# Kernel optimization log

Hardware: AMD Instinct MI355X
Metric: run time of the kernel (lower is better)

The kernel has to match this reference:

```python
"""Hybrid streaming-encoder trunk: 4 layers, YOCO-style dual path.

Layers 0..N_A-1 (mixer A): macaron half SwiGLU -> [chunked gMLP spatial gating | 4-head memory
cross-attention] -> macaron half SwiGLU.
The stream after the last A layer (including its second half-FFN) is normalised once and projected
once into the shared stick-breaking K/V, used by every B layer.
Layers N_A..DEPTH-1 (mixer B): macaron half SwiGLU -> [stick-breaking attention over the shared
K/V | 4-head memory cross-attention] -> macaron half SwiGLU.
Each token-mixing sub-layer uses one combined input projection whose columns are split among its
head groups, and one output projection over the concatenated group outputs.
Final RMSNorm.

Inputs : x (BATCH, SEQ, D_MODEL) float32, mem (BATCH, N_MEM, D_MODEL) float32, plus weights.
Output : (BATCH, SEQ, D_MODEL).
"""
import jax, jax.numpy as jnp
from jax import lax
import numpy as np

D_MODEL = 1024
BATCH = 2
SEQ = 8192
DEPTH = 4

CHUNK = 64
N_A = DEPTH // 2
N_B = DEPTH - N_A
N_MEM = 256
MEM_HEADS = 4
MEM_HEAD_DIM = D_MODEL // 16
MEM_W = MEM_HEADS * MEM_HEAD_DIM
GM_W = D_MODEL - MEM_W
GM_GROUPS = 6
GM_GC = GM_W // GM_GROUPS
GM_CHUNK = 128
SB_W = D_MODEL - MEM_W
SB_HEAD_DIM = 64
SB_HEADS = SB_W // SB_HEAD_DIM
SB_BLOCK = 128
D_FF = 2816
EPS = 1e-6


def rms_norm(x, g):
    xf = x.astype(jnp.float32)
    r = lax.rsqrt(jnp.mean(xf * xf, axis=-1, keepdims=True) + EPS)
    return (xf * r).astype(x.dtype) * g


def half_swiglu(x, g, w_gate, w_up, w_down):
    h = rms_norm(x, g)
    return (jax.nn.silu(h @ w_gate) * (h @ w_up)) @ w_down


def memory_attention(q, mem_kv):
    b, s, _ = q.shape
    k, v = jnp.split(mem_kv, 2, axis=-1)
    q = q.reshape(b, s, MEM_HEADS, MEM_HEAD_DIM)
    k = k.reshape(b, N_MEM, MEM_HEADS, MEM_HEAD_DIM)
    v = v.reshape(b, N_MEM, MEM_HEADS, MEM_HEAD_DIM)
    scores = jnp.einsum('bshd,bmhd->bhsm', q, k).astype(jnp.float32) * (MEM_HEAD_DIM ** -0.5)
    p = jax.nn.softmax(scores, axis=-1).astype(v.dtype)
    return jnp.einsum('bhsm,bmhd->bshd', p, v).reshape(b, s, MEM_W)


def gmlp_chunk_mask():
    pos = np.arange(GM_CHUNK)
    return jnp.asarray((pos[None, :] // CHUNK) <= (pos[:, None] // CHUNK))


def gmlp_spatial_gating(u, v, v_gain, w_s, b_s):
    b, s, _ = u.shape
    v = rms_norm(v, v_gain)
    vb = v.reshape(b, s // GM_CHUNK, GM_CHUNK, GM_GROUPS, GM_GC)
    w = jnp.where(gmlp_chunk_mask()[None], w_s, 0.0).astype(v.dtype)
    mixed = jnp.einsum('gts,bnsgc->bntgc', w, vb) + b_s.T[None, None, :, :, None]
    return u * mixed.reshape(b, s, GM_W)


def stick_breaking_attention(q, k, v):
    b, s, h, d = q.shape
    nblk = s // SB_BLOCK
    qb = q.reshape(b, nblk, SB_BLOCK, h, d).transpose(1, 0, 2, 3, 4)
    starts = jnp.arange(nblk, dtype=jnp.int32) * SB_BLOCK
    key_pos = jnp.arange(s, dtype=jnp.int32)
    scale = d ** -0.5

    def block(args):
        qi, start = args
        z = jnp.einsum('bqhd,bkhd->bhqk', qi, k).astype(jnp.float32) * scale
        qpos = start + jnp.arange(SB_BLOCK, dtype=jnp.int32)
        causal = key_pos[None, :] < qpos[:, None]
        log_beta = jax.nn.log_sigmoid(z)
        log_one_minus = jnp.where(causal, jax.nn.log_sigmoid(-z), 0.0)
        suffix = lax.cumsum(log_one_minus, axis=3, reverse=True) - log_one_minus
        a = jnp.where(causal, jnp.exp(log_beta + suffix), 0.0).astype(v.dtype)
        return jnp.einsum('bhqk,bkhd->bqhd', a, v)

    out = lax.map(block, (qb, starts))
    return out.transpose(1, 0, 2, 3, 4).reshape(b, s, h * d)


def setup_inputs(seed: int = 0) -> dict:
    key = jax.random.key(seed)
    ks = iter(jax.random.split(key, 32))
    f32 = jnp.float32

    def w(shape, fan_in):
        return jax.random.normal(next(ks), shape, f32) * (fan_in ** -0.5)

    def gain(shape):
        return 1.0 + 0.02 * jax.random.normal(next(ks), shape, f32)

    return {
        "x": jax.random.normal(next(ks), (BATCH, SEQ, D_MODEL), f32),
        "mem": jax.random.normal(next(ks), (BATCH, N_MEM, D_MODEL), f32),
        "ffn1_norm": gain((DEPTH, D_MODEL)),
        "ffn1_w_gate": w((DEPTH, D_MODEL, D_FF), D_MODEL),
        "ffn1_w_up": w((DEPTH, D_MODEL, D_FF), D_MODEL),
        "ffn1_w_down": w((DEPTH, D_FF, D_MODEL), D_FF),
        "mix_norm": gain((DEPTH, D_MODEL)),
        "ffn2_norm": gain((DEPTH, D_MODEL)),
        "ffn2_w_gate": w((DEPTH, D_MODEL, D_FF), D_MODEL),
        "ffn2_w_up": w((DEPTH, D_MODEL, D_FF), D_MODEL),
        "ffn2_w_down": w((DEPTH, D_FF, D_MODEL), D_FF),
        "mem_norm": gain((D_MODEL,)),
        "w_mem_kv": w((DEPTH, D_MODEL, 2 * MEM_W), D_MODEL),
        "a_w_in": w((N_A, D_MODEL, 2 * GM_W + MEM_W), D_MODEL),
        "a_v_norm": gain((N_A, GM_W)),
        "a_w_spatial": w((N_A, GM_GROUPS, GM_CHUNK, GM_CHUNK), GM_CHUNK),
        "a_b_spatial": gain((N_A, GM_GROUPS, GM_CHUNK)),
        "a_w_out": w((N_A, GM_W + MEM_W, D_MODEL), GM_W + MEM_W),
        "kv_norm": gain((D_MODEL,)),
        "w_kv": w((D_MODEL, 2 * SB_W), D_MODEL),
        "b_w_in": w((N_B, D_MODEL, SB_W + MEM_W), D_MODEL),
        "b_w_out": w((N_B, SB_W + MEM_W, D_MODEL), SB_W + MEM_W),
        "final_norm": gain((D_MODEL,)),
    }


def reference(x, mem, ffn1_norm, ffn1_w_gate, ffn1_w_up, ffn1_w_down, mix_norm,
              ffn2_norm, ffn2_w_gate, ffn2_w_up, ffn2_w_down, mem_norm, w_mem_kv,
              a_w_in, a_v_norm, a_w_spatial, a_b_spatial, a_w_out,
              kv_norm, w_kv, b_w_in, b_w_out, final_norm):
    b, s, _ = x.shape
    mem_h = rms_norm(mem, mem_norm)
    shared_k = shared_v = None
    for l in range(DEPTH):
        if l == N_A:
            kv = rms_norm(x, kv_norm) @ w_kv
            shared_k, shared_v = jnp.split(kv, 2, axis=-1)
            shared_k = shared_k.reshape(b, s, SB_HEADS, SB_HEAD_DIM)
            shared_v = shared_v.reshape(b, s, SB_HEADS, SB_HEAD_DIM)

        x = x + 0.5 * half_swiglu(x, ffn1_norm[l], ffn1_w_gate[l], ffn1_w_up[l], ffn1_w_down[l])

        h = rms_norm(x, mix_norm[l])
        mem_kv = mem_h @ w_mem_kv[l]
        if l < N_A:
            i = l
            proj = h @ a_w_in[i]
            uv = jax.nn.gelu(proj[..., :2 * GM_W])
            u, v = uv[..., :GM_W], uv[..., GM_W:]
            q_mem = proj[..., 2 * GM_W:]
            y_tok = gmlp_spatial_gating(u, v, a_v_norm[i], a_w_spatial[i], a_b_spatial[i])
            y = jnp.concatenate([y_tok, memory_attention(q_mem, mem_kv)], axis=-1)
            x = x + y @ a_w_out[i]
        else:
            j = l - N_A
            proj = h @ b_w_in[j]
            q_sb = proj[..., :SB_W].reshape(b, s, SB_HEADS, SB_HEAD_DIM)
            q_mem = proj[..., SB_W:]
            y_tok = stick_breaking_attention(q_sb, shared_k, shared_v)
            y = jnp.concatenate([y_tok, memory_attention(q_mem, mem_kv)], axis=-1)
            x = x + y @ b_w_out[j]

        x = x + 0.5 * half_swiglu(x, ffn2_norm[l], ffn2_w_gate[l], ffn2_w_up[l], ffn2_w_down[l])
    return rms_norm(x, final_norm)
```

## Files before the change

### kernel.hip

```cpp
#include <hip/hip_runtime.h>
#include <hip/hip_cooperative_groups.h>
#include <cstdio>
#include <cstdint>
namespace cg = cooperative_groups;
__device__ __forceinline__ int lane_id_opaque() { int l = __builtin_amdgcn_mbcnt_hi(~0u, __builtin_amdgcn_mbcnt_lo(~0u, 0u)); asm volatile("" : "+v"(l)); return l; }
namespace pg8 {
#define PG8_LAS __attribute__((address_space(3)))
typedef unsigned short bf16_t;
typedef short bf16x8 __attribute__((ext_vector_type(8)));
typedef float f32x4 __attribute__((ext_vector_type(4)));
typedef unsigned u32x4 __attribute__((ext_vector_type(4)));
constexpr int BM = 256, BK = 64, HALF = 128, HTB = HALF * BK * 2  , STAGE_BYTES = 8 * HTB, NXCD = 8, WGM = 8;

__host__ __device__ __forceinline__ int lds_byte(int r, int c) { const int st = (r >> 4) * 2 + (c >> 5), rr = r & 15, cc = c & 31, ob = rr * 64 + cc * 2; return st * 1024 + (ob ^ (((ob >> 9) & 1) << 5)); }
__host__ __device__ __forceinline__ void stage_rc(int b, int& R, int& C) { const int st = b / 1024, sb = b % 1024, swz = sb ^ (((sb >> 9) & 1) << 5); R = (st >> 1) * 16 + swz / 64; C = (st & 1) * 32 + (swz % 64) / 2; }
__host__ __device__ __forceinline__ int perm32(int rho) { const int n = rho >> 4, i = rho & 15; return 8 * (i >> 2) + 4 * n + (i & 3); }

struct Unit { int pm, pn, ord; };
struct Gemm { const bf16_t* A; const bf16_t* Bt; int M, N, K; };

struct StaticOrder {
    int nM, nN, nwg, G, c;
    __host__ __device__ void init(int M, int N, int G_, int c_) { nM = M / BM; nN = N / BM; nwg = nM * nN; G = G_; c = c_; }
    __host__ __device__ bool next(int i, Unit& u) const {
// ... 293 lines not shown
                const int row = row0 + ai * 128 + m * 16, b = row >> 13, s = row & 8191;
                const float rr = rtab[u.ord * 256 + (row & 255)];
                float ss = 0.f;
#pragma unroll
                for (int bj = 0; bj < 2; ++bj) {
                    float v[8];
#pragma unroll
                    for (int n = 0; n < 2; ++n)
#pragma unroll
                        for (int j = 0; j < 4; ++j) v[4 * n + j] = acc[ai][bj][m][n][j] * rr;
                    if (u.pn < 6) {
#pragma unroll
                        for (int e = 0; e < 8; ++e) v[e] = gelu_tanh_f(v[e]);
                    }
                    if (u.pn < 3) {
                        u32x4 w; w.x = pk2(v[0], v[1]); w.y = pk2(v[2], v[3]); w.z = pk2(v[4], v[5]); w.w = pk2(v[6], v[7]);
                        *(u32x4*)(U + (size_t)row * 768 + u.pn * 256 + bj * 128 + cw) = w;
                    } else if (u.pn < 6) {
                        const int cv = (u.pn - 3) * 256 + bj * 128 + cw;
                        bf16_t* vp = VTA + (((size_t)b * (SEQ / 128) + (s >> 7)) * 768 + cv) * 128 + (s & 127);
#pragma unroll
                        for (int e = 0; e < 8; e += 2) { ss += v[e] * v[e] + v[e + 1] * v[e + 1]; const unsigned p = pk2(v[e], v[e + 1]); vp[e * 128] = (bf16_t)(p & 0xffffu); vp[(e + 1) * 128] = (bf16_t)(p >> 16); }
                    } else {
                        u32x4 w; w.x = pk2(v[0], v[1]); w.y = pk2(v[2], v[3]); w.z = pk2(v[4], v[5]); w.w = pk2(v[6], v[7]);
                        *(u32x4*)(QM + (size_t)row * 256 + bj * 128 + cw) = w;
                    }
                }
                if (u.pn >= 3 && u.pn < 6) { ss += __shfl_xor(ss, 16); ss += __shfl_xor(ss, 32); if (fq == 0) sq_add(vsq + row, ss); }
            }
    }
};
struct EpiProjB {
    static constexpr bool PERM = true, AFTER_DRAIN = false;
    bf16_t* P; const LAS float* rtab;
    __device__ __forceinline__ void operator()(const f32x4 (&acc)[2][2][4][2], const Unit& u, int wr, int wc, int fr_in, int fq_in) const {
        int fr = fr_in, fq = fq_in; asm volatile("" : "+v"(fr), "+v"(fq));
        const int row0 = u.pm * 256 + wr * 64 + fr, col0 = u.pn * 256 + wc * 32 + 8 * fq;
#pragma unroll
        for (int ai = 0; ai < 2; ++ai)
#pragma unroll
            for (int m = 0; m < 4; ++m) {
                const int row = row0 + ai * 128 + m * 16;
                const float rr = rtab[u.ord * 256 + (row & 255)];
#pragma unroll
                for (int bj = 0; bj < 2; ++bj) {
                    const f32x4 v0 = acc[ai][bj][m][0] * rr, v1 = acc[ai][bj][m][1] * rr;
                    u32x4 w; w.x = pk2(v0[0], v0[1]); w.y = pk2(v0[2], v0[3]); w.z = pk2(v1[0], v1[1]); w.w = pk2(v1[2], v1[3]);
                    *(u32x4*)(P + (size_t)row * DM + col0 + bj * 128) = w;
                }
            }
    }
};
struct EpiMemKV {
    static constexpr bool PERM = true, AFTER_DRAIN = false;
    bf16_t* KM; bf16_t* VMT; const sq_t* memsq;
    __device__ __forceinline__ void operator()(const f32x4 (&acc)[2][2][4][2], const Unit& u, int wr, int wc, int fr_in, int fq_in) const {
        int fr = fr_in, fq = fq_in; asm volatile("" : "+v"(fr), "+v"(fq));
        const int row0 = u.pm * 256 + wr * 64 + fr;
#pragma unroll
        for (int ai = 0; ai < 2; ++ai)
#pragma unroll
            for (int m = 0; m < 4; ++m) {
                const int row = row0 + ai * 128 + m * 16, b = row >> 8, key = row & 255;
                const float rr = __builtin_amdgcn_rsqf(sq_read(memsq + row) * (1.f / 1024.f) + EPS);
#pragma unroll
                for (int bj = 0; bj < 2; ++bj) {
                    const int c = u.pn * 256 + bj * 128 + wc * 32 + 8 * fq, l = c >> 9, cc = c & 511;
                    float v[8];
#pragma unroll
                    for (int n = 0; n < 2; ++n)
#pragma unroll
                        for (int j = 0; j < 4; ++j) v[4 * n + j] = acc[ai][bj][m][n][j] * rr;
                    if (cc < 256) {
                        const int head = cc >> 6, d = cc & 63;
                        u32x4 w; w.x = pk2(v[0], v[1]); w.y = pk2(v[2], v[3]); w.z = pk2(v[4], v[5]); w.w = pk2(v[6], v[7]);
                        *(u32x4*)(KM + ((size_t)((l * 2 + b) * 4 + head) * 256 + key) * 64 + d) = w;
                    } else {
                        const int cv = cc - 256, head = cv >> 6, d = cv & 63;
                        bf16_t* vp = VMT + (((size_t)((l * 2 + b) * 4 + head) * 4 + (key >> 6)) * 64 + d) * 64 + (key & 63);
#pragma unroll
                        for (int e = 0; e < 8; e += 2) { const unsigned p = pk2(v[e], v[e + 1]); vp[e * 64] = (bf16_t)(p & 0xffffu); vp[(e + 1) * 64] = (bf16_t)(p >> 16); }
                    }
                }
            }
    }
};


__device__ __forceinline__ void tile_load(const bf16_t* __restrict__ g, size_t gstride, u32x4 (&r)[8], int lane) {
    const bf16_t* p = g + (size_t)(lane >> 3) * gstride + 8 * (lane & 7);
#pragma unroll
    for (int i = 0; i < 8; ++i) r[i] = *(const u32x4*)(p + (size_t)(8 * i) * gstride);
}
__device__ __forceinline__ void tile_store(LAS unsigned char* t, const u32x4 (&r)[8], int lane) {
#pragma unroll
    for (int i = 0; i < 8; ++i) { const int row = 8 * i + (lane >> 3); *(LAS u32x4*)(t + row * 128 + ((((lane & 7) ^ (row >> 1)) & 7) << 4)) = r[i]; }
}
__device__ __forceinline__ bf16x8 tile_frag(const LAS unsigned char* t, int row, int chunk) { return *(const LAS bf16x8*)(t + row * 128 + (((chunk ^ (row >> 1)) & 7) << 4)); }

__device__ __forceinline__ void qtile_to_frags(const bf16_t* __restrict__ g  , size_t pitch, LAS unsigned char* img  , bf16x8 (&qf)[4], int lane) {
    u32x4 r[4];
    const bf16_t* p = g + (size_t)(lane >> 3) * pitch + 8 * (lane & 7);
#pragma unroll
    for (int i = 0; i < 4; ++i) r[i] = *(const u32x4*)(p + (size_t)(8 * i) * pitch);
#pragma unroll
    for (int i = 0; i < 4; ++i) { const int row = 8 * i + (lane >> 3); *(LAS u32x4*)(img + row * 128 + ((((lane & 7) ^ (row >> 1)) & 7) << 4)) = r[i]; }
#pragma unroll
    for (int ks = 0; ks < 4; ++ks) qf[ks] = tile_frag(img, lane & 31, 2 * ks + (lane >> 5));
}
__device__ __forceinline__ void otile_store(const f32x16& o0, const f32x16& o1, float scale, LAS unsigned char* img  , bf16_t* __restrict__ g  , int lane) {
    const int q = lane & 31, h = lane >> 5;
#pragma unroll
    for (int g4 = 0; g4 < 4; ++g4) {
        u32x2 w0, w1;
        w0.x = pk2(o0[4 * g4] * scale, o0[4 * g4 + 1] * scale); w0.y = pk2(o0[4 * g4 + 2] * scale, o0[4 * g4 + 3] * scale);
        w1.x = pk2(o1[4 * g4] * scale, o1[4 * g4 + 1] * scale); w1.y = pk2(o1[4 * g4 + 2] * scale, o1[4 * g4 + 3] * scale);
        *(LAS u32x2*)(img + q * 128 + (((g4 ^ (q >> 1)) & 7) << 4) + 8 * h) = w0;
        *(LAS u32x2*)(img + q * 128 + ((((4 + g4) ^ (q >> 1)) & 7) << 4) + 8 * h) = w1;
    }
#pragma unroll
    for (int i = 0; i < 4; ++i) { const int row = 8 * i + (lane >> 3), c = lane & 7; const u32x4 v = *(const LAS u32x4*)(img + row * 128 + (((c ^ (row >> 1)) & 7) << 4)); *(u32x4*)(g + (size_t)row * DM + 8 * c) = v; }
}

__device__ __forceinline__ void sb_attn_wave(const bf16_t* __restrict__ P, const bf16_t* __restrict__ Kb, const bf16_t* __restrict__ VTb, bf16_t* __restrict__ Y, int b, int hd, int qb, int lane, LAS unsigned char* tl  ) {
    const int q = lane & 31, h = lane >> 5;
    const int kap = 16 * ((q >> 2) & 1) + (q & 3) + 4 * (q >> 3);
    const int qpos = qb * 32 + q;
    bf16x8 qf[4];
    const bf16_t* Kh = Kb + (size_t)(b * NH + hd) * SEQ * 64;
    const bf16_t* Vh = VTb + (size_t)(b * NH + hd) * 64 * SEQ;
    LAS unsigned char* Kt = tl; LAS unsigned char* Vt = tl + 8192;
    u32x4 rk[8], rv[8];
    { const int kf = ((qb * 32 + 31) >> 6) * 64; tile_load(Kh + (size_t)kf * 64, 64, rk, lane); tile_load(Vh + (size_t)kf * 64, 64, rv, lane); }
    qtile_to_frags(P + (size_t)(b * SEQ + qb * 32) * DM + hd * 64, DM, Vt, qf, lane);
    f32x16 o0, o1;
#pragma unroll
    for (int i = 0; i < 16; ++i) { o0[i] = 0.f; o1[i] = 0.f; }
    float carry = 1.f;
    const float c1 = 0.125f * 1.4426950408889634f;
    for (int kt = (qb * 32 + 31) >> 6; kt >= 0; --kt) {
        const int k0 = kt * 64;
        tile_store(Kt, rk, lane); tile_store(Vt, rv, lane);
        if (kt > 0) { tile_load(Kh + (size_t)(k0 - 64) * 64, 64, rk, lane); tile_load(Vh + (size_t)(k0 - 64) * 64, 64, rv, lane); }
        f32x16 s0, s1;
#pragma unroll
        for (int i = 0; i < 16; ++i) { s0[i] = 0.f; s1[i] = 0.f; }
#pragma unroll
        for (int ks = 0; ks < 4; ++ks) {
            const bf16x8 a0 = tile_frag(Kt, kap, 2 * ks + h), a1 = tile_frag(Kt, 32 + kap, 2 * ks + h);
            s0 = MFMA32(a0, qf[ks], s0); s1 = MFMA32(a1, qf[ks], s1);
        }
        const int kb0 = k0 + 16 * h, kb1 = kb0 + 32;
        float T0 = 1.f, T1 = 1.f;
#pragma unroll
        for (int r = 0; r < 16; ++r) {
            { const float z = s0[r] * c1; const float t = ex2(-fabsf(z)); const float rc = rcpf_(1.f + t), tr = t * rc; const bool cz = (kb0 + r < qpos); s0[r] = cz ? (z >= 0.f ? rc : tr) : 0.f; T0 *= cz ? (z >= 0.f ? tr : rc) : 1.f; }
            { const float z = s1[r] * c1; const float t = ex2(-fabsf(z)); const float rc = rcpf_(1.f + t), tr = t * rc; const bool cz = (kb1 + r < qpos); s1[r] = cz ? (z >= 0.f ? rc : tr) : 0.f; T1 *= cz ? (z >= 0.f ? tr : rc) : 1.f; }
        }
        const float To0 = __shfl_xor(T0, 32), To1 = __shfl_xor(T1, 32);
        const float off1 = h ? 1.f : To1;
        const float off0 = h ? (To1 * T1) : (To0 * (T1 * To1));
        float run = carry * off1;
#pragma unroll
        for (int r = 15; r >= 0; --r) { const float be = s1[r]; s1[r] = be * run; run *= (1.f - be); }
        run = carry * off0;
#pragma unroll
        for (int r = 15; r >= 0; --r) { const float be = s0[r]; s0[r] = be * run; run *= (1.f - be); }
        carry *= (T0 * T1) * (To0 * To1);
#pragma unroll
        for (int s2 = 0; s2 < 2; ++s2) {
            u32x4 p0, p1;
            p0.x = pk2(s0[8 * s2 + 0], s0[8 * s2 + 1]); p0.y = pk2(s0[8 * s2 + 2], s0[8 * s2 + 3]); p0.z = pk2(s0[8 * s2 + 4], s0[8 * s2 + 5]); p0.w = pk2(s0[8 * s2 + 6], s0[8 * s2 + 7]);
            p1.x = pk2(s1[8 * s2 + 0], s1[8 * s2 + 1]); p1.y = pk2(s1[8 * s2 + 2], s1[8 * s2 + 3]); p1.z = pk2(s1[8 * s2 + 4], s1[8 * s2 + 5]); p1.w = pk2(s1[8 * s2 + 6], s1[8 * s2 + 7]);
            const bf16x8 pf0 = __builtin_bit_cast(bf16x8, p0), pf1 = __builtin_bit_cast(bf16x8, p1);
            const bf16x8 va00 = tile_frag(Vt, q, 2 * h + s2), va01 = tile_frag(Vt, 32 + q, 2 * h + s2);
            const bf16x8 va10 = tile_frag(Vt, q, 4 + 2 * h + s2), va11 = tile_frag(Vt, 32 + q, 4 + 2 * h + s2);
            o0 = MFMA32(va00, pf0, o0); o1 = MFMA32(va01, pf0, o1);
            o0 = MFMA32(va10, pf1, o0); o1 = MFMA32(va11, pf1, o1);
        }
        if (__all(carry < 1e-37f)) break;
    }
    otile_store(o0, o1, 1.f, Kt, Y + (size_t)(b * SEQ + qb * 32) * DM + hd * 64, lane);
}

__device__ __forceinline__ void mem_attn_wave(const bf16_t* __restrict__ Qrow  , int qpitch, const bf16_t* __restrict__ Km  , const bf16_t* __restrict__ Vm  ,
                                              bf16_t* __restrict__ Yrow  , int lane, LAS unsigned char* tl  ) {
    const int q = lane & 31, h = lane >> 5;
    const int kap = 16 * ((q >> 2) & 1) + (q & 3) + 4 * (q >> 3);
    bf16x8 qf[4];
    LAS unsigned char* Kt = tl; LAS unsigned char* Vt = tl + 8192;
    u32x4 rk[8], rv[8];
    tile_load(Km, 64, rk, lane); tile_load(Vm, 64, rv, lane);
    qtile_to_frags(Qrow, (size_t)qpitch, Vt, qf, lane);
    f32x16 o0, o1;
#pragma unroll
    for (int i = 0; i < 16; ++i) { o0[i] = 0.f; o1[i] = 0.f; }
    const float c1 = 0.125f * 1.4426950408889634f;
    float mrun = -3.0e38f, sum = 0.f;
#pragma unroll 1
    for (int t = 0; t < 4; ++t) {
        tile_store(Kt, rk, lane); tile_store(Vt, rv, lane);
        if (t < 3) { tile_load(Km + (size_t)(t + 1) * 64 * 64, 64, rk, lane); tile_load(Vm + (size_t)(t + 1) * 64 * 64, 64, rv, lane); }
        f32x16 s0, s1;
#pragma unroll
        for (int i = 0; i < 16; ++i) { s0[i] = 0.f; s1[i] = 0.f; }
#pragma unroll
        for (int ks = 0; ks < 4; ++ks) { s0 = MFMA32(tile_frag(Kt, kap, 2 * ks + h), qf[ks], s0); s1 = MFMA32(tile_frag(Kt, 32 + kap, 2 * ks + h), qf[ks], s1); }
        float mt = -3.0e38f;
#pragma unroll
        for (int i = 0; i < 16; ++i) mt = fmaxf(mt, fmaxf(s0[i], s1[i]));
        mt = fmaxf(mt, __shfl_xor(mt, 32));
        const float mnew = fmaxf(mrun, mt), alpha = ex2((mrun - mnew) * c1), mb = mnew * c1;
        mrun = mnew; sum *= alpha;
#pragma unroll
        for (int i = 0; i < 16; ++i) { const float p0 = ex2(s0[i] * c1 - mb), p1 = ex2(s1[i] * c1 - mb); s0[i] = p0; s1[i] = p1; sum += p0 + p1; o0[i] *= alpha; o1[i] *= alpha; }
#pragma unroll
        for (int s2 = 0; s2 < 2; ++s2) {
            u32x4 p0, p1;
            p0.x = pk2(s0[8 * s2 + 0], s0[8 * s2 + 1]); p0.y = pk2(s0[8 * s2 + 2], s0[8 * s2 + 3]); p0.z = pk2(s0[8 * s2 + 4], s0[8 * s2 + 5]); p0.w = pk2(s0[8 * s2 + 6], s0[8 * s2 + 7]);
            p1.x = pk2(s1[8 * s2 + 0], s1[8 * s2 + 1]); p1.y = pk2(s1[8 * s2 + 2], s1[8 * s2 + 3]); p1.z = pk2(s1[8 * s2 + 4], s1[8 * s2 + 5]); p1.w = pk2(s1[8 * s2 + 6], s1[8 * s2 + 7]);
            const bf16x8 pf0 = __builtin_bit_cast(bf16x8, p0), pf1 = __builtin_bit_cast(bf16x8, p1);
            o0 = MFMA32(tile_frag(Vt, q, 2 * h + s2), pf0, o0); o1 = MFMA32(tile_frag(Vt, 32 + q, 2 * h + s2), pf0, o1);
            o0 = MFMA32(tile_frag(Vt, q, 4 + 2 * h + s2), pf1, o0); o1 = MFMA32(tile_frag(Vt, 32 + q, 4 + 2 * h + s2), pf1, o1);
        }
    }
    sum += __shfl_xor(sum, 32);
    otile_store(o0, o1, 1.f / sum, Kt, Yrow, lane);
}

__device__ __forceinline__ void gmlp_wave(const float* __restrict__ Wg  , const float* __restrict__ bias  , const float* __restrict__ gain  ,
                                          const bf16_t* __restrict__ VT  , const sq_t* __restrict__ vsq  , const bf16_t* __restrict__ Ur  ,
                                          bf16_t* __restrict__ Yr  , int tblk, int lane, LAS float* rvs  , LAS unsigned char* tl  ) {
    const int q = lane & 31, h = lane >> 5;
    f32x16 X[4];
#pragma unroll
    for (int cb = 0; cb < 4; ++cb)
#pragma unroll
        for (int i = 0; i < 16; ++i) X[cb][i] = 0.f;
    const int nsh = tblk < 2 ? 1 : 2;
    u32x4 rk[8];
    tile_load(VT, 128, rk, lane);
    {
        f32x2v r; r.x = __builtin_amdgcn_rsqf(sq_read(vsq + 2 * lane) * (1.f / 768.f) + EPS); r.y = __builtin_amdgcn_rsqf(sq_read(vsq + 2 * lane + 1) * (1.f / 768.f) + EPS);
        *(LAS f32x2v*)(rvs + 2 * lane) = r; asm volatile("s_waitcnt lgkmcnt(0)" ::: "memory");
    }
    const float* wld = Wg + (32 * tblk + (lane >> 4)) * 128 + 4 * (lane & 15);
    f32x4 rw[8];
#pragma unroll
    for (int i = 0; i < 8; ++i) rw[i] = *(const f32x4*)(wld + (4 * i) * 128);
#pragma unroll 1
    for (int sh = 0; sh < nsh; ++sh) {
        bf16x8 af[4];
        {
            LAS unsigned char* wimg = tl + 8192;
#pragma unroll
            for (int i = 0; i < 8; ++i) { const int tl_ = 4 * i + (lane >> 4), rho = 2 * tl_ + ((lane >> 3) & 1); *(LAS f32x4*)(wimg + rho * 128 + ((((lane & 7) ^ tl_) & 7) << 4)) = rw[i]; }
            if (sh + 1 < nsh) {
#pragma unroll
                for (int i = 0; i < 8; ++i) rw[i] = *(const f32x4*)(wld + (4 * i) * 128 + 64 * (sh + 1));
            }
        }
#pragma unroll
        for (int k4 = 0; k4 < 4; ++k4) {
            const int ks = 4 * sh + k4;
            const LAS unsigned char* wr_ = tl + 8192 + (2 * q + (k4 >> 1)) * 128; const int c16 = 4 * (k4 & 1) + 2 * h;
            const f32x4 w0 = *(const LAS f32x4*)(wr_ + (((c16 ^ q) & 7) << 4)), w1 = *(const LAS f32x4*)(wr_ + ((((c16 + 1) ^ q) & 7) << 4));
            const f32x4 q0 = *(const LAS f32x4*)(rvs + 16 * ks + 8 * h), q1 = *(const LAS f32x4*)(rvs + 16 * ks + 8 * h + 4);
            u32x4 ap; ap.x = pk2(w0[0] * q0[0], w0[1] * q0[1]); ap.y = pk2(w0[2] * q0[2], w0[3] * q0[3]); ap.z = pk2(w1[0] * q1[0], w1[1] * q1[1]); ap.w = pk2(w1[2] * q1[2], w1[3] * q1[3]);
            af[k4] = __builtin_bit_cast(bf16x8, ap);
        }
#pragma unroll
        for (int ch = 0; ch < 2; ++ch) {
            LAS unsigned char* img = tl + ch * 8192;
            tile_store(img, rk, lane);
            if (ch == 0) tile_load(VT + 64 * 128 + 64 * sh, 128, rk, lane);
            else if (sh + 1 < nsh) tile_load(VT + 64 * (sh + 1), 128, rk, lane);
#pragma unroll
            for (int k4 = 0; k4 < 4; ++k4)
#pragma unroll
                for (int c2 = 0; c2 < 2; ++c2) X[2 * ch + c2] = MFMA32(af[k4], tile_frag(img, 32 * c2 + q, 2 * k4 + h), X[2 * ch + c2]);
        }
    }
    LAS float* mt = (LAS float*)tl;
    f32x4 bv[4];
#pragma unroll
    for (int g4 = 0; g4 < 4; ++g4) bv[g4] = *(const f32x4*)(bias + 32 * tblk + 8 * g4 + 4 * h);
#pragma unroll
    for (int cb = 0; cb < 4; ++cb) {
        const float gn = gain[32 * cb + q];
#pragma unroll
        for (int i = 0; i < 16; ++i) mt[((i & 3) + 8 * (i >> 2) + 4 * h) * 128 + 32 * cb + q] = gn * X[cb][i] + bv[i >> 2][i & 3];
    }
#pragma unroll
    for (int i8 = 0; i8 < 8; ++i8) {
        const int t = 4 * i8 + (lane >> 4), c8 = 8 * (lane & 15);
        const u32x4 uu = *(const u32x4*)(Ur + (size_t)(32 * tblk + t) * 768 + c8);
        const f32x4 m0 = *(const LAS f32x4*)(mt + t * 128 + c8), m1 = *(const LAS f32x4*)(mt + t * 128 + c8 + 4);
        u32x4 o;
        o.x = pk2(__uint_as_float(uu.x << 16) * m0[0], __uint_as_float(uu.x & 0xffff0000u) * m0[1]); o.y = pk2(__uint_as_float(uu.y << 16) * m0[2], __uint_as_float(uu.y & 0xffff0000u) * m0[3]);
        o.z = pk2(__uint_as_float(uu.z << 16) * m1[0], __uint_as_float(uu.z & 0xffff0000u) * m1[1]); o.w = pk2(__uint_as_float(uu.w << 16) * m1[2], __uint_as_float(uu.w & 0xffff0000u) * m1[3]);
        *(u32x4*)(Yr + (size_t)(32 * tblk + t) * DM + c8) = o;
    }
}

#define LDS_WAIT() asm volatile("s_waitcnt lgkmcnt(0)" ::: "memory")
struct WItem { const float* src; const float* g; bf16_t* dst; int N, K, k0, n0, drow0; bool valid; };
__device__ __forceinline__ WItem witem_decode(const cparams_t p, int it) {
    constexpr int IT_G = 16 * 88, IT_MEM = 16 * 16, IT_IN = 16 * 56, IT_OUT = 16 * 32, IT_LAYER = 6 * IT_G + IT_MEM + IT_IN + IT_OUT;
    bf16_t* Wb = (bf16_t*)(p->ws + WS_W);
    WItem w; w.g = nullptr; w.K = 1024; w.valid = true;
// ... 108 lines not shown
#define XB_XCNT(j)  (256  + 64 * (j))
#define XB_XSUB(j)  (1280 + 64 * (j))
#define XB_XGEN(j)  (2304 + 64 * (j))
#define XB_TOP      3328
#define XB_TOPGEN   3392
#define XCD_BAR_WORDS 3456
#define XB_SPIN_CAP (1u << 18)

__device__ __forceinline__ unsigned xb_ld(unsigned* p)              { return __hip_atomic_load(p, __ATOMIC_RELAXED, __HIP_MEMORY_SCOPE_AGENT); }
__device__ __forceinline__ unsigned xb_add(unsigned* p, unsigned v) { return __hip_atomic_fetch_add(p, v, __ATOMIC_RELAXED, __HIP_MEMORY_SCOPE_AGENT); }
__device__ __forceinline__ unsigned xb_xcc_id() { return (unsigned)__builtin_amdgcn_s_getreg((3 << 11) | 20) & 0xFu; }
#define XB_SPIN(cond, bar) do { unsigned _sp = 0; while (cond) { __builtin_amdgcn_s_sleep(1); \
    if ((++_sp & 255u) == 0u) { if (xb_ld(&(bar)[XB_TMO])) break; if (_sp > XB_SPIN_CAP) { atomicAdd(&(bar)[XB_TMO], 1u); break; } } } } while (0)

struct XcdBarrier {
    unsigned* bar; unsigned x;
    volatile LAS unsigned* st;
};

__device__ __forceinline__ XcdBarrier xcd_barrier_post(unsigned* bar, volatile LAS unsigned* st) {
    XcdBarrier b; b.bar = bar; b.x = xb_xcc_id(); b.st = st;
    if (threadIdx.x == 0) (void)xb_add(&bar[XB_XCNT(b.x)], 1u);
    return b;
}
__device__ __forceinline__ void xcd_barrier_complete(unsigned* bar, unsigned x, unsigned& nloc, unsigned& nx) {
    const unsigned G = gridDim.x * gridDim.y * gridDim.z;
    unsigned sum, cnt, mine, sp = 0u;
    for (;;) {
        sum = 0u; cnt = 0u; mine = 0u;
#pragma unroll
        for (unsigned j = 0; j < 16; ++j) { const unsigned c = xb_ld(&bar[XB_XCNT(j)]); sum += c; cnt += (c > 0u) ? 1u : 0u; mine = (j == x) ? c : mine; }
        if (sum == G) break;
        __builtin_amdgcn_s_sleep(1);
        if ((++sp & 255u) == 0u) { if (xb_ld(&bar[XB_TMO])) break; if (sp > XB_SPIN_CAP) { atomicAdd(&bar[XB_TMO], 1u); break; } }
    }
    nloc = mine > 0u ? mine : 1u; nx = cnt > 0u ? cnt : 1u;
}

__device__ __forceinline__ void xcd_barrier(const XcdBarrier& b) {
    asm volatile("s_waitcnt vmcnt(0)" ::: "memory");
    __syncthreads();
    if (threadIdx.x == 0) {
        unsigned* bar = b.bar;
        __builtin_amdgcn_s_waitcnt(0);
        unsigned nloc = b.st[0], nx = b.st[1];
        if (nloc == 0u) { xcd_barrier_complete(bar, b.x, nloc, nx); b.st[0] = nloc; b.st[1] = nx; }
        const unsigned old = xb_add(&bar[XB_XSUB(b.x)], 1u);
        const unsigned gen = old / nloc;
        if (old + 1u == (gen + 1u) * nloc) {
            __builtin_amdgcn_fence(__ATOMIC_RELEASE, "agent");
            asm volatile("s_waitcnt vmcnt(0)" ::: "memory");
            const unsigned og = xb_add(&bar[XB_TOP], 1u);
            const unsigned tg = og / nx;
            if (og + 1u == (tg + 1u) * nx) xb_add(&bar[XB_TOPGEN], 1u);
            else XB_SPIN(xb_ld(&bar[XB_TOPGEN]) == tg, bar);
            __builtin_amdgcn_fence(__ATOMIC_ACQUIRE, "agent");
            xb_add(&bar[XB_XGEN(b.x)], 1u);
            asm volatile("s_waitcnt vmcnt(0)" ::: "memory");
        } else {
            XB_SPIN(xb_ld(&bar[XB_XGEN(b.x)]) == gen, bar);
            __builtin_amdgcn_fence(__ATOMIC_ACQUIRE, "agent");
            asm volatile("s_waitcnt vmcnt(0)" ::: "memory");
        }
    }
    __syncthreads();
}
struct MemOrder {
    int G, c;
    __device__ bool next(int i, Unit& u) const { const int L = i * G + c; if (L >= 16) return false; u.pm = L & 1; u.pn = L >> 1; u.ord = i; return true; }
    __device__ __forceinline__ void a_ready(const Unit&) const {}
    __device__ __forceinline__ void done(const Unit&) const {}
};
constexpr int RTAB_OFF = 136192;
template <class Sched> __device__ __forceinline__ void fill_rtab(LAS unsigned char* lds, const Sched& S, const sq_t* rowsq, int wave_id) {
    const int tid = wave_id * 64 + lane_id_opaque();
    LAS float* rt = (LAS float*)(lds + RTAB_OFF);
#pragma unroll 1
    for (int i = 0; i < 8; ++i) {
        Unit u; if (!S.next(i, u)) break;
        if ((tid >> 8) == (i & 1)) rt[i * 256 + (tid & 255)] = __builtin_amdgcn_rsqf(sq_read(rowsq + u.pm * 256 + (tid & 255)) * (1.f / 1024.f) + EPS);
    }
    __syncthreads();
}
#define GRID_SYNC() _Pragma("unroll 1") for (int rs_ = 0; rs_ < REP_SYNC; ++rs_) xcd_barrier(xbar)
#define GRID_SYNC_CG() do { asm volatile("s_waitcnt vmcnt(0) lgkmcnt(0)" ::: "memory"); __syncthreads(); grid.sync(); __builtin_amdgcn_fence(__ATOMIC_ACQUIRE, "agent"); asm volatile("s_waitcnt vmcnt(0)" ::: "memory"); __syncthreads(); } while (0)
__global__ void __launch_bounds__(NWAVES * 64, 2) yoco_fwd(Params p_args_in_kernarg_segment) {
    extern __shared__ __attribute__((aligned(16))) unsigned char lds_raw[];
    LAS unsigned char* lds = (LAS unsigned char*)lds_raw;
    cg::grid_group grid = cg::this_grid();
    const int wave = __builtin_amdgcn_readfirstlane((int)threadIdx.x >> 6);
    const int G = gridDim.x, bx = blockIdx.x;
    const int gw = bx * NWAVES + wave, NGW = G * NWAVES;
    if (threadIdx.x < 16) ((LAS unsigned*)(lds + 131072))[threadIdx.x] = 0u;
    __syncthreads();
    const XcdBarrier xbar = xcd_barrier_post((unsigned*)(kparams()->ws + WS_CTL + CTL_BAR), (volatile LAS unsigned*)(lds + 131072));
    grid.sync();
#pragma unroll 1
    for (int rp = 0; rp < REP_PRO; ++rp) prologue(kparams(), lds, gw, NGW, wave, lane_id_opaque());
    GRID_SYNC();

#pragma unroll 1
    for (int ph = 0; ph < 28; ++ph) {
        const int l = ph / 7, t = ph % 7;
        const int lane = lane_id_opaque();
        const cparams_t p = kparams(); unsigned char* ws = p->ws;
        sq_t* rowsq = (sq_t*)(ws + WS_CTL + CTL_ROWSQ);
        sq_t* vsqb = (sq_t*)(ws + WS_CTL + CTL_VSQ);
        const sq_t* memsq = (const sq_t*)(ws + WS_CTL + CTL_MEMSQ);
        bf16_t* Wb = (bf16_t*)(ws + WS_W);
        bf16_t* XB = (bf16_t*)(ws + WS_XB);
        bf16_t* Hb = (bf16_t*)(ws + WS_H);
        bf16_t* Ub = (bf16_t*)(ws + WS_U); bf16_t* VTA = (bf16_t*)(ws + WS_VTA); bf16_t* QM = (bf16_t*)(ws + WS_QM); bf16_t* Pb = (bf16_t*)(ws + WS_P); bf16_t* Yb = (bf16_t*)(ws + WS_Y);
        bf16_t* Kb = (bf16_t*)(ws + WS_K); bf16_t* VTb = (bf16_t*)(ws + WS_VT);
        bf16_t* MB = (bf16_t*)(ws + WS_MEMB); bf16_t* KM = (bf16_t*)(ws + WS_KMEM); bf16_t* VMT = (bf16_t*)(ws + WS_VMEMT);
        bf16_t* Wl = Wb + (size_t)l * L_STRIDE;
        if (t == 0 || t == 5) {
            const bool kv = (t == 0 && l == 2);
            const int N = kv ? 7168 : 5632;
            const int slice = kv ? -1 : (l == 0 ? (t == 0 ? 0 : 1) : l == 1 ? (t == 0 ? 2 : 3) : (l == 2 ? 4 : -1));
            const int GG = (slice >= 0 && G >= 64) ? G - 16 : G;
            if (bx >= GG) {
                convert_items(p, (LAS float*)(lds + wave * 16384), true, slice * WI_SLICE, (slice + 1) * WI_SLICE < WI_DEFERRED ? (slice + 1) * WI_SLICE : WI_DEFERRED, (bx - GG) * NWAVES + wave, 16 * NWAVES, lane);
            } else {
                pg8::Gemm g{XB, Wl + (t == 0 ? L_GU1 : L_GU2), MROWS, N, 1024}; pg8::StaticOrder S; S.init(MROWS, N, GG, bx);
                fill_rtab(lds, S, rowsq + (size_t)(3 * l + (t == 0 ? 0 : 2)) * MROWS, wave);
                EpiSwiGLU E{Hb, (const LAS float*)(lds + RTAB_OFF), Kb, VTb};
#pragma unroll 1
                for (int rp = 0; rp < REP_GU; ++rp) pg8::gemm_phase<EpiSwiGLU, pg8::StaticOrder, true, true>(lds, g, S, E, wave);
                if (ph == 0) {
                    pg8::Gemm gm{MB, (const bf16_t*)(ws + WS_WMEM), BATCH * NMEM, 2048, 1024}; MemOrder SM{GG, (bx + 16) % GG};
                    EpiMemKV EM{KM, VMT, memsq};
                    pg8::gemm_phase<EpiMemKV, MemOrder, true, true>(lds, gm, SM, EM, wave);
                }
            }
        } else if (t == 1 || t == 4 || t == 6) {
            const bool outp = (t == 4);
            pg8::Gemm g{outp ? Yb : Hb, Wl + (t == 1 ? L_D1 : (t == 4 ? L_OUT : L_D2)), MROWS, 1024, outp ? 1024 : FF}; pg8::StaticOrder S; S.init(MROWS, 1024, G, bx);
            EpiResid E{XB, rowsq + (size_t)(3 * l + (t == 1 ? 1 : (t == 4 ? 2 : 3))) * MROWS, outp ? 1.0f : 0.5f};
            pg8::gemm_phase<EpiResid, pg8::StaticOrder, true, true>(lds, g, S, E, wave);
        } else if (t == 2) {
            const sq_t* rs = rowsq + (size_t)(3 * l + 1) * MROWS;
            if (l < 2) {
                pg8::Gemm g{XB, Wl + L_IN, MROWS, 1792, 1024}; pg8::StaticOrder S; S.init(MROWS, 1792, G, bx);
                fill_rtab(lds, S, rs, wave);
                EpiProjA E{Ub, VTA, QM, (const LAS float*)(lds + RTAB_OFF), vsqb + (size_t)l * MROWS};
#pragma unroll 1
                for (int rp = 0; rp < REP_IN; ++rp) pg8::gemm_phase<EpiProjA, pg8::StaticOrder, true, true>(lds, g, S, E, wave);
            } else {
                pg8::Gemm g{XB, Wl + L_IN, MROWS, 1024, 1024}; pg8::StaticOrder S; S.init(MROWS, 1024, G, bx);
                fill_rtab(lds, S, rs, wave);
                EpiProjB E{Pb, (const LAS float*)(lds + RTAB_OFF)};
#pragma unroll 1
                for (int rp = 0; rp < REP_IN; ++rp) pg8::gemm_phase<EpiProjB, pg8::StaticOrder, true, true>(lds, g, S, E, wave);
                asm volatile("s_waitcnt vmcnt(0)" ::: "memory"); __syncthreads();
                __builtin_amdgcn_fence(__ATOMIC_ACQUIRE, "agent"); asm volatile("s_waitcnt vmcnt(0)" ::: "memory");
#pragma unroll 1
                for (int i = 0; ; ++i) {
                    pg8::Unit u; if (!S.next(i, u)) break;
                    const int b = u.pm >> 5, qb0 = (u.pm & 31) * 8;
#pragma unroll 1
                    for (int e = wave; e < 32; e += NWAVES) {
                        const int lane2 = lane_id_opaque(); const int j = e >> 3, qb = qb0 + (e & 7), row0 = b * SEQ + qb * 32;
                        if (u.pn < 3) sb_attn_wave(Pb, Kb, VTb, Yb, b, 4 * u.pn + j, qb, lane2, lds + wave * 16384);
                        else mem_attn_wave(Pb + (size_t)row0 * DM + 768 + j * 64, DM, KM + (size_t)((l * 2 + b) * 4 + j) * 256 * 64, VMT + (size_t)((l * 2 + b) * 4 + j) * 64 * 256,
                                           Yb + (size_t)row0 * DM + 768 + j * 64, lane2, lds + wave * 16384);
                    }
                }
            }
        } else {
#pragma unroll 1
          for (int rp = 0; rp < REP_MIX; ++rp) {
            if (l < 2) {
                constexpr int NU_G = 128 * 6 * 4, NU = NU_G + 2048;
                for (int u = gw; u < NU; u += NGW) {
                    const int lane = lane_id_opaque();
                    if (u < NU_G) {
                        const int w = u / 24, rem = u % 24, g = rem >> 2, tblk = rem & 3, b = w >> 6, s0 = (w & 63) * 128, row0 = b * SEQ + s0;
                        gmlp_wave(p->a_w_sp + (size_t)(l * 6 + g) * 16384, p->a_b_sp + (l * 6 + g) * 128, p->a_v_norm + l * 768 + g * 128,
                                  VTA + (((size_t)b * (SEQ / 128) + (w & 63)) * 768 + g * 128) * 128, vsqb + (size_t)l * MROWS + row0, Ub + (size_t)row0 * 768 + g * 128, Yb + (size_t)row0 * DM + g * 128, tblk, lane, (LAS float*)(lds + 132096 + wave * 512), lds + wave * 16384);
                    } else {
                        const int v = u - NU_G, qb = v & 255, head = (v >> 8) & 3, b = v >> 10, row0 = b * SEQ + qb * 32;
                        mem_attn_wave(QM + (size_t)row0 * 256 + head * 64, 256, KM + (size_t)((l * 2 + b) * 4 + head) * 256 * 64, VMT + (size_t)((l * 2 + b) * 4 + head) * 64 * 256,
                                      Yb + (size_t)row0 * DM + 768 + head * 64, lane, lds + wave * 16384);
                    }
                }
            }
          }
        }
        if (t == 2 && l >= 2) continue;
        GRID_SYNC();
    }
    {
        const cparams_t p = kparams(); const sq_t* rs = (const sq_t*)(p->ws + WS_CTL + CTL_ROWSQ) + (size_t)12 * MROWS; const int lane = lane_id_opaque();
        const f32x4* gr = (const f32x4*)p->final_norm + lane;
        f32x4 gv[4];
#pragma unroll
        for (int j = 0; j < 4; ++j) gv[j] = gr[64 * j];
        const bf16_t* XBf = (const bf16_t*)(p->ws + WS_XB);
        for (int m = gw; m < MROWS; m += 2 * NGW) {
            const bool two = (m + NGW) < MROWS; const int m2 = two ? m + NGW : m;
            const float r0 = __builtin_amdgcn_rsqf(sq_read(rs + m) * (1.f / 1024.f) + EPS), r1 = __builtin_amdgcn_rsqf(sq_read(rs + m2) * (1.f / 1024.f) + EPS);
            const u32x2* x0 = (const u32x2*)(XBf + (size_t)m * DM) + lane; const u32x2* x1 = (const u32x2*)(XBf + (size_t)m2 * DM) + lane;
            f32x4* o0 = (f32x4*)(p->out + (size_t)m * DM) + lane; f32x4* o1 = (f32x4*)(p->out + (size_t)m2 * DM) + lane;
            u32x2 a[4], b[4];
#pragma unroll
            for (int j = 0; j < 4; ++j) { a[j] = x0[64 * j]; b[j] = x1[64 * j]; }
#pragma unroll
            for (int j = 0; j < 4; ++j) {
                const f32x4 av = {__uint_as_float(a[j].x << 16), __uint_as_float(a[j].x & 0xffff0000u), __uint_as_float(a[j].y << 16), __uint_as_float(a[j].y & 0xffff0000u)};
                const f32x4 bv = {__uint_as_float(b[j].x << 16), __uint_as_float(b[j].x & 0xffff0000u), __uint_as_float(b[j].y << 16), __uint_as_float(b[j].y & 0xffff0000u)};
                o0[64 * j] = av * r0 * gv[j]; if (two) o1[64 * j] = bv * r1 * gv[j];
            }
        }
    }
}

extern "C" void kernel_launch(void* const* d_in, const int* in_sizes, int n_in, void* d_out, int out_size, void* d_ws, size_t ws_size, hipStream_t stream) {
    static int grid = 0;
    if (grid == 0) {
        if (n_in != 23 || in_sizes[0] != MROWS * DM || out_size != MROWS * DM || ws_size < WS_END) {
            fprintf(stderr, "kernel_launch: unexpected problem (n_in %d, in0 %d, out %d, ws %zu; need ws >= %zu)\n", n_in, n_in > 0 ? in_sizes[0] : -1, out_size, ws_size, (size_t)WS_END); grid = -1; return; }
        int dev = 0, cus = 0, per_cu = 0;
        (void)hipGetDevice(&dev); (void)hipDeviceGetAttribute(&cus, hipDeviceAttributeMultiprocessorCount, dev);
        if (hipFuncSetAttribute((const void*)yoco_fwd, hipFuncAttributeMaxDynamicSharedMemorySize, LDS_BYTES) != hipSuccess) { fprintf(stderr, "kernel_launch: hipFuncSetAttribute failed\n"); grid = -1; return; }
        if (hipOccupancyMaxActiveBlocksPerMultiprocessor(&per_cu, (const void*)yoco_fwd, NWAVES * 64, LDS_BYTES) != hipSuccess || per_cu < 1) { fprintf(stderr, "kernel_launch: occupancy query failed (%d)\n", per_cu); per_cu = 1; }
        (void)hipGetLastError();
        grid = cus * 1;
        if (grid <= 0) grid = 256;
    }
    if (grid < 0) return;
    (void)hipMemsetAsync((char*)d_ws + WS_CTL, 0, CTL_BYTES, stream);
    Params p{};
    const float** pp = (const float**)&p;
    for (int i = 0; i < 23; ++i) pp[i] = (const float*)d_in[i];
    p.out = (float*)d_out; p.ws = (unsigned char*)d_ws;
    void* args[] = {&p};
    hipError_t e = hipLaunchCooperativeKernel((const void*)yoco_fwd, dim3(grid), dim3(NWAVES * 64), args, LDS_BYTES, stream);
    if (e != hipSuccess) fprintf(stderr, "kernel_launch: cooperative launch failed: %s (grid %d)\n", hipGetErrorString(e), grid);
}
```

Measured before the change: 2.757 ms.

## Move stick-breaking attention to a separate grid-synced phase and skip masking for full blocks

Result: faster. 2.694 ms (median of 2 runs) (-2.3%).

```diff
diff --git a/kernel.hip b/kernel.hip
--- a/kernel.hip
+++ b/kernel.hip
@@ -469,10 +469,18 @@
         }
         const int kb0 = k0 + 16 * h, kb1 = kb0 + 32;
         float T0 = 1.f, T1 = 1.f;
-#pragma unroll
-        for (int r = 0; r < 16; ++r) {
-            { const float z = s0[r] * c1; const float t = ex2(-fabsf(z)); const float rc = rcpf_(1.f + t), tr = t * rc; const bool cz = (kb0 + r < qpos); s0[r] = cz ? (z >= 0.f ? rc : tr) : 0.f; T0 *= cz ? (z >= 0.f ? tr : rc) : 1.f; }
-            { const float z = s1[r] * c1; const float t = ex2(-fabsf(z)); const float rc = rcpf_(1.f + t), tr = t * rc; const bool cz = (kb1 + r < qpos); s1[r] = cz ? (z >= 0.f ? rc : tr) : 0.f; T1 *= cz ? (z >= 0.f ? tr : rc) : 1.f; }
+        if (k0 + 64 <= qb * 32) {
+#pragma unroll
+            for (int r = 0; r < 16; ++r) {
+                { const float t = ex2(-fmaxf(s0[r] * c1, -60.f)); const float be = rcpf_(1.f + t); s0[r] = be; T0 *= t * be; }
+                { const float t = ex2(-fmaxf(s1[r] * c1, -60.f)); const float be = rcpf_(1.f + t); s1[r] = be; T1 *= t * be; }
+            }
+        } else {
+#pragma unroll
+            for (int r = 0; r < 16; ++r) {
+                { const float z = s0[r] * c1; const float t = ex2(-fabsf(z)); const float rc = rcpf_(1.f + t), tr = t * rc; const bool cz = (kb0 + r < qpos); s0[r] = cz ? (z >= 0.f ? rc : tr) : 0.f; T0 *= cz ? (z >= 0.f ? tr : rc) : 1.f; }
+                { const float z = s1[r] * c1; const float t = ex2(-fabsf(z)); const float rc = rcpf_(1.f + t), tr = t * rc; const bool cz = (kb1 + r < qpos); s1[r] = cz ? (z >= 0.f ? rc : tr) : 0.f; T1 *= cz ? (z >= 0.f ? tr : rc) : 1.f; }
+            }
         }
         const float To0 = __shfl_xor(T0, 32), To1 = __shfl_xor(T1, 32);
         const float off1 = h ? 1.f : To1;
@@ -887,20 +895,6 @@
                 EpiProjB E{Pb, (const LAS float*)(lds + RTAB_OFF)};
 #pragma unroll 1
                 for (int rp = 0; rp < REP_IN; ++rp) pg8::gemm_phase<EpiProjB, pg8::StaticOrder, true, true>(lds, g, S, E, wave);
-                asm volatile("s_waitcnt vmcnt(0)" ::: "memory"); __syncthreads();
-                __builtin_amdgcn_fence(__ATOMIC_ACQUIRE, "agent"); asm volatile("s_waitcnt vmcnt(0)" ::: "memory");
-#pragma unroll 1
-                for (int i = 0; ; ++i) {
-                    pg8::Unit u; if (!S.next(i, u)) break;
-                    const int b = u.pm >> 5, qb0 = (u.pm & 31) * 8;
-#pragma unroll 1
-                    for (int e = wave; e < 32; e += NWAVES) {
-                        const int lane2 = lane_id_opaque(); const int j = e >> 3, qb = qb0 + (e & 7), row0 = b * SEQ + qb * 32;
-                        if (u.pn < 3) sb_attn_wave(Pb, Kb, VTb, Yb, b, 4 * u.pn + j, qb, lane2, lds + wave * 16384);
-                        else mem_attn_wave(Pb + (size_t)row0 * DM + 768 + j * 64, DM, KM + (size_t)((l * 2 + b) * 4 + j) * 256 * 64, VMT + (size_t)((l * 2 + b) * 4 + j) * 64 * 256,
-                                           Yb + (size_t)row0 * DM + 768 + j * 64, lane2, lds + wave * 16384);
-                    }
-                }
             }
         } else {
 #pragma unroll 1
@@ -919,10 +913,22 @@
                                       Yb + (size_t)row0 * DM + 768 + head * 64, lane, lds + wave * 16384);
                     }
                 }
+            } else {
+                constexpr int NU_S = 2 * NH * 256, NU = NU_S + 2048;
+                for (int u = gw; u < NU; u += NGW) {
+                    const int lane = lane_id_opaque();
+                    if (u < NU_S) {
+                        const int qb = u & 255, bh = u >> 8, hd = bh % NH, b = bh / NH;
+                        sb_attn_wave(Pb, Kb, VTb, Yb, b, hd, qb, lane, lds + wave * 16384);
+                    } else {
+                        const int v = u - NU_S, qb = v & 255, head = (v >> 8) & 3, b = v >> 10, row0 = b * SEQ + qb * 32;
+                        mem_attn_wave(Pb + (size_t)row0 * DM + 768 + head * 64, DM, KM + (size_t)((l * 2 + b) * 4 + head) * 256 * 64, VMT + (size_t)((l * 2 + b) * 4 + head) * 64 * 256,
+                                      Yb + (size_t)row0 * DM + 768 + head * 64, lane, lds + wave * 16384);
+                    }
+                }
             }
           }
         }
-        if (t == 2 && l >= 2) continue;
         GRID_SYNC();
     }
     {
```
